# Optimization experiments

Hardware: AMD Instinct MI355X
Metric: run time of the kernel (lower is better)

Reference implementation:

```python
import jax, jax.numpy as jnp
from jax import lax
import numpy as np

D_MODEL = 2048
BATCH = 4
SEQ = 8192
DEPTH = 1
DEC_BATCH = 8
DEC_SEQ = 64
PAST_LEN = 2048

CHUNK = 64
EPS = 1e-6
M_EXPAND = 2
M_D_INNER = M_EXPAND * D_MODEL
M_HEAD_DIM = 64
M_N_HEADS = M_D_INNER // M_HEAD_DIM
M_N_GROUPS = 8
M_D_STATE = 128
M_D_CONV = 4
M_CONV_DIM = M_D_INNER + 2 * M_N_GROUPS * M_D_STATE
F_N_HEADS = 16
F_HEAD_DIM = 128
F_WIDTH = F_N_HEADS * F_HEAD_DIM
Q_BLOCK = 128
D_FF = 5504
FFN_CONV = 3
N_MOD = 6
IN_SIZES = (M_D_INNER, M_CONV_DIM, M_N_HEADS, F_WIDTH, F_WIDTH, F_WIDTH, F_N_HEADS, D_MODEL, D_MODEL)
IN_COLS = M_D_INNER + M_CONV_DIM + M_N_HEADS + 3 * F_WIDTH + F_N_HEADS + 2 * D_MODEL


def _rms(x):
    xf = x.astype(jnp.float32)
    return (xf * lax.rsqrt(jnp.mean(xf * xf, axis=-1, keepdims=True) + EPS)).astype(x.dtype)


def _split_cols(t, sizes):
    outs, off = [], 0
    for s in sizes:
        outs.append(t[..., off:off + s])
        off += s
    return outs


def _causal_dwconv(u, buf, w, b):
    width = w.shape[0]
    L = u.shape[1]
    up = jnp.concatenate([buf.astype(u.dtype), u], axis=1)
    y = b
    for j in range(width):
        y = y + up[:, j:j + L] * w[j]
    return y, up[:, L:]


def _ssd(x, dt, a, bm, cm, h0):
    bsz, L, H, P = x.shape
    G, N = bm.shape[2], bm.shape[3]
    Hg = H // G
    Q = min(CHUNK, L)
    nc = L // Q

    def to_chunks(t):
        return jnp.moveaxis(t.reshape((bsz, nc, Q) + t.shape[2:]), 1, 0)

    xs = (to_chunks(x.reshape(bsz, L, G, Hg, P)), to_chunks(dt.reshape(bsz, L, G, Hg)),
          to_chunks(bm), to_chunks(cm))
    causal = jnp.tril(jnp.ones((Q, Q), dtype=bool))
    a_g = a.astype(jnp.float32).reshape(G, Hg)

    def step(h, inp):
        xc, dtc, bc, cc = inp
        cum = jnp.cumsum(dtc.astype(jnp.float32) * a_g, axis=1)
        seg = cum[:, :, None] - cum[:, None, :]
        lmat = jnp.exp(jnp.where(causal[None, :, :, None, None], seg, -jnp.inf))
        xdt = xc * dtc[..., None]
        cb = jnp.einsum('bqgn,bsgn->bqsg', cc, bc)
        y = jnp.einsum('bqsg,bqsgh,bsghp->bqghp', cb, lmat, xdt)
        y = y + jnp.einsum('bqgn,bghpn->bqghp', cc, h) * jnp.exp(cum)[..., None]
        decay_end = jnp.exp(cum[:, -1:] - cum)
        h = h * jnp.exp(cum[:, -1])[..., None, None] + jnp.einsum('bsgn,bsgh,bsghp->bghpn', bc, decay_end, xdt)
        return h, y.astype(jnp.float32)

    h, ys = lax.scan(step, h0.astype(jnp.float32).reshape(bsz, G, Hg, P, N), xs)
    y = jnp.moveaxis(ys, 0, 1).reshape(bsz, L, H, P).astype(x.dtype)
    return y, h.reshape(bsz, H, P, N).astype(h0.dtype)


def _fox_attention(q, k, v, cum_q, cum_k, pos_q, pos_k):
    bsz, T, H, Dh = q.shape
    QB = min(Q_BLOCK, T)
    nb = T // QB
    scale = Dh ** -0.5
    ck = jnp.swapaxes(cum_k, 1, 2)

    def blocks(t):
        return jnp.moveaxis(t.reshape((bsz, nb, QB) + t.shape[2:]), 1, 0)

    def one(args):
        qi, cqi, pi = args
        s = jnp.einsum('bqhd,bkhd->bhqk', qi, k).astype(jnp.float32) * scale
        s = s + jnp.swapaxes(cqi, 1, 2)[..., None] - ck[:, :, None, :]
        mask = pos_k[None, :] <= pi[:, None]
        p = jax.nn.softmax(jnp.where(mask, s, -jnp.inf), axis=-1)
        return jnp.einsum('bhqk,bkhd->bqhd', p.astype(v.dtype), v)

    o = lax.map(one, (blocks(q), blocks(cum_q), pos_q.reshape(nb, QB)))
    return jnp.moveaxis(o, 0, 1).reshape(bsz, T, H, Dh)


def _layer(x, c, k_past, v_past, logf_past, ssm_h0, mconv_buf, ffn_buf, p):
    bsz, T, _ = x.shape
    p0 = k_past.shape[1]
    mod = jnp.einsum('bd,de->be', jax.nn.silu(c), p['w_ada']) + p['b_ada']
    sh1, sc1, g1, sh2, sc2, g2 = jnp.split(mod, N_MOD, axis=-1)
    h = _rms(x) * p['norm1_w'] * (1 + sc1[:, None]) + sh1[:, None]
    proj = jnp.einsum('btd,de->bte', h, p['w_in'])
    z, xbc, dt_raw, q, k, v, f_raw, gm_raw, gf_raw = _split_cols(proj, IN_SIZES)

    xbc, new_mconv = _causal_dwconv(xbc, mconv_buf, p['m_conv_w'], p['m_conv_b'])
    xbc = jax.nn.silu(xbc)
    xm, bm, cm = _split_cols(xbc, (M_D_INNER, M_N_GROUPS * M_D_STATE, M_N_GROUPS * M_D_STATE))
    xm = xm.reshape(bsz, T, M_N_HEADS, M_HEAD_DIM)
    dt = jax.nn.softplus(dt_raw + p['m_dt_bias'])
    a = -jnp.exp(p['m_a_log'])
    ym, new_h = _ssd(xm, dt, a, bm.reshape(bsz, T, M_N_GROUPS, M_D_STATE),
                     cm.reshape(bsz, T, M_N_GROUPS, M_D_STATE), ssm_h0)
    ym = (ym + xm * p['m_d'][:, None]).reshape(bsz, T, M_D_INNER) * jax.nn.silu(z)
    ym = _rms(ym.reshape(bsz, T, M_N_GROUPS, M_D_INNER // M_N_GROUPS)).reshape(bsz, T, M_D_INNER) * p['m_norm_w']
    ym = jnp.einsum('bte,ed->btd', ym, p['w_proj_m'])

    q = _rms(q.reshape(bsz, T, F_N_HEADS, F_HEAD_DIM)) * p['q_norm_w']
    k = _rms(k.reshape(bsz, T, F_N_HEADS, F_HEAD_DIM)) * p['k_norm_w']
    v = v.reshape(bsz, T, F_N_HEADS, F_HEAD_DIM)
    logf = jax.nn.log_sigmoid((f_raw + p['f_bias']).astype(jnp.float32))
    k_all = jnp.concatenate([k_past.astype(k.dtype), k], axis=1)
    v_all = jnp.concatenate([v_past.astype(v.dtype), v], axis=1)
    cum_all = jnp.cumsum(jnp.concatenate([logf_past.astype(jnp.float32), logf], axis=1), axis=1)
    pos_k = jnp.arange(p0 + T)
    yf = _fox_attention(q, k_all, v_all, cum_all[:, p0:], cum_all, p0 + jnp.arange(T), pos_k)
    yf = jnp.einsum('bte,ed->btd', yf.reshape(bsz, T, F_WIDTH), p['w_proj_f'])

    mix = jax.nn.sigmoid(gm_raw) * ym + jax.nn.sigmoid(gf_raw) * yf
    x = x + g1[:, None] * jnp.einsum('btd,de->bte', mix, p['w_out'])

    h2 = _rms(x) * p['norm2_w'] * (1 + sc2[:, None]) + sh2[:, None]
    u = jnp.einsum('btd,de->bte', h2, p['w_up'])
    u, new_ffn = _causal_dwconv(u, ffn_buf, p['ffn_conv_w'], p['ffn_conv_b'])
    ua, ub = _split_cols(u, (D_FF, D_FF))
    x = x + g2[:, None] * jnp.einsum('btf,fd->btd', jax.nn.silu(ua) * ub, p['w_down'])
    return x, k, v, logf.astype(x.dtype), new_h, new_mconv, new_ffn


def setup_inputs(seed: int = 0) -> dict:
    key = jax.random.key(seed)
    ks = iter(jax.random.split(key, 40))

    def nrm(shape, s=1.0):
        return s * jax.random.normal(next(ks), shape, jnp.float32)

    def uni(shape, lo, hi):
        return jax.random.uniform(next(ks), shape, jnp.float32, lo, hi)

    dt0 = jnp.exp(uni((DEPTH, M_N_HEADS), np.log(1e-3), np.log(1e-1)))
    return {
        "x_prompt": nrm((BATCH, SEQ, D_MODEL)),
        "x_sample": nrm((DEC_BATCH, DEC_SEQ, D_MODEL)),
        "c_prompt": nrm((BATCH, D_MODEL)),
        "c_sample": nrm((DEC_BATCH, D_MODEL)),
        "cache_fox_k": nrm((DEPTH, DEC_BATCH, PAST_LEN, F_N_HEADS, F_HEAD_DIM)),
        "cache_fox_v": nrm((DEPTH, DEC_BATCH, PAST_LEN, F_N_HEADS, F_HEAD_DIM)),
        "cache_fox_logf": jax.nn.log_sigmoid(2.0 + nrm((DEPTH, DEC_BATCH, PAST_LEN, F_N_HEADS))),
        "state_ssm": nrm((DEPTH, DEC_BATCH, M_N_HEADS, M_HEAD_DIM, M_D_STATE), 0.1),
        "state_mamba_conv": nrm((DEPTH, DEC_BATCH, M_D_CONV - 1, M_CONV_DIM)),
        "state_ffn_conv": nrm((DEPTH, DEC_BATCH, FFN_CONV - 1, 2 * D_FF)),
        "norm1_w": 1.0 + nrm((DEPTH, D_MODEL), 0.02),
        "norm2_w": 1.0 + nrm((DEPTH, D_MODEL), 0.02),
        "w_ada": nrm((DEPTH, D_MODEL, N_MOD * D_MODEL), 0.5 * D_MODEL ** -0.5),
        "b_ada": nrm((DEPTH, N_MOD * D_MODEL), 0.02),
        "w_in": nrm((DEPTH, D_MODEL, IN_COLS), D_MODEL ** -0.5),
        "m_conv_w": nrm((DEPTH, M_D_CONV, M_CONV_DIM), M_D_CONV ** -0.5),
        "m_conv_b": nrm((DEPTH, M_CONV_DIM), 0.02),
        "m_dt_bias": dt0 + jnp.log(-jnp.expm1(-dt0)),
        "m_a_log": jnp.log(uni((DEPTH, M_N_HEADS), 1.0, 16.0)),
        "m_d": 1.0 + nrm((DEPTH, M_N_HEADS), 0.02),
        "m_norm_w": 1.0 + nrm((DEPTH, M_D_INNER), 0.02),
        "f_bias": 2.0 + nrm((DEPTH, F_N_HEADS), 0.1),
        "q_norm_w": 1.0 + nrm((DEPTH, F_HEAD_DIM), 0.02),
        "k_norm_w": 1.0 + nrm((DEPTH, F_HEAD_DIM), 0.02),
        "w_proj_m": nrm((DEPTH, M_D_INNER, D_MODEL), M_D_INNER ** -0.5),
        "w_proj_f": nrm((DEPTH, F_WIDTH, D_MODEL), F_WIDTH ** -0.5),
        "w_out": nrm((DEPTH, D_MODEL, D_MODEL), D_MODEL ** -0.5),
        "w_up": nrm((DEPTH, D_MODEL, 2 * D_FF), D_MODEL ** -0.5),
        "ffn_conv_w": nrm((DEPTH, FFN_CONV, 2 * D_FF), FFN_CONV ** -0.5),
        "ffn_conv_b": nrm((DEPTH, 2 * D_FF), 0.02),
        "w_down": nrm((DEPTH, D_FF, D_MODEL), D_FF ** -0.5),
    }


def reference(x_prompt, x_sample, c_prompt, c_sample, cache_fox_k, cache_fox_v, cache_fox_logf,
              state_ssm, state_mamba_conv, state_ffn_conv, norm1_w, norm2_w, w_ada, b_ada, w_in,
              m_conv_w, m_conv_b, m_dt_bias, m_a_log, m_d, m_norm_w, f_bias, q_norm_w, k_norm_w,
              w_proj_m, w_proj_f, w_out, w_up, ffn_conv_w, ffn_conv_b, w_down):
    bp, dtp = x_prompt.shape[0], x_prompt.dtype
    xp, xs = x_prompt, x_sample
    outs_p = [[] for _ in range(6)]
# ... rest of the reference not shown
```

## Files before the change

### kernel.hip

```cpp
#include <hip/hip_runtime.h>
#include <hip/hip_cooperative_groups.h>
#include <hip/hip_bf16.h>
#include <cstdio>
#include <cstdint>
namespace cg = cooperative_groups;
namespace pg8 {
#define PG8_LAS __attribute__((address_space(3)))
typedef unsigned short bf16_t;
typedef short bf16x8 __attribute__((ext_vector_type(8)));
typedef float f32x4 __attribute__((ext_vector_type(4)));
typedef unsigned u32x4 __attribute__((ext_vector_type(4)));
constexpr int BM = 256, BK = 64, HALF = 128, HTB = HALF * BK * 2  , STAGE_BYTES = 8 * HTB, NXCD = 8, WGM = 8;

__host__ __device__ __forceinline__ int lds_byte(int r, int c) { const int st = (r >> 4) * 2 + (c >> 5), rr = r & 15, cc = c & 31, ob = rr * 64 + cc * 2; return st * 1024 + (ob ^ (((ob >> 9) & 1) << 5)); }
__host__ __device__ __forceinline__ void stage_rc(int b, int& R, int& C) { const int st = b / 1024, sb = b % 1024, swz = sb ^ (((sb >> 9) & 1) << 5); R = (st >> 1) * 16 + swz / 64; C = (st & 1) * 32 + (swz % 64) / 2; }
__host__ __device__ __forceinline__ int perm32(int rho) { const int n = rho >> 4, i = rho & 15; return 8 * (i >> 2) + 4 * n + (i & 3); }

struct Unit { int pm, pn; };
struct Gemm { const bf16_t* A; const bf16_t* Bt; int M, N, K; };

struct StaticOrder {
    int nM, nN, nwg, G, c;
    __host__ __device__ void init(int M, int N, int G_, int c_) { nM = M / BM; nN = N / BM; nwg = nM * nN; G = G_; c = c_; }
    __host__ __device__ bool next(int i, Unit& u) const {
// ... 320 lines not shown
        for (int d0 = 0; d0 < 8; ++d0) S.qr[d0] = load8<TIn>(nxt.Q + (size_t)(wid * QBLK + r32) * PITCH + d0 * 16 + hi * 8); }
    SBAR();
    finishSM(pA0, pA1, alA, l_reg, pa0, pa1, pa2, pa3); SBAR();
    if constexpr (F32) {
#pragma unroll
        for (int e = 8; e < 16; ++e) S.tq[e] = *(const f32x4*)QROW(e); SBAR(); }
#undef QROW
    pv_tile<0, SK>(o, vb0, pa0, pa1, pa2, pa3, ACT(even ? NT - 2 : NT - 1));
    if (even) { MASKT(pB0, pB1, NT - 1); partialSM(pB0, pB1, m_reg, mnB, alB); __syncthreads(); RESC(alB);
        finishSM(pB0, pB1, alB, l_reg, pa0, pa1, pa2, pa3); SBAR(); pv_tile<1, SK>(o, vb0, pa0, pa1, pa2, pa3, ACT(NT - 1)); }
    SBAR(); SEAM_K0();
    if (hi == 0) li_l[r32] = l_reg; asm volatile("s_waitcnt lgkmcnt(0)" ::: "memory");
    float rli[16];
#pragma unroll
    for (int r = 0; r < 16; ++r) rli[r] = __builtin_amdgcn_rcpf(li_l[crow(r, hi)]);
    int tidE = tid; asm volatile("" : "+v"(tidE));
    const int widE = __builtin_amdgcn_readfirstlane(tidE >> 6), r32E = tidE & 31, hiE = (tidE >> 5) & 1;
    TOut* Ow = cur.O + (size_t)(widE * QBLK) * PITCH; const bool wval = widE * QBLK < cur.nvalid;
    if (wval) {
#pragma unroll
    for (int r = 0; r < 16; ++r) { const int orow = crow(r, hiE);
#pragma unroll
        for (int d0 = 0; d0 < 4; ++d0) { const float v = o[d0][r] * rli[r];
            if constexpr (same_t<TOut, float>::v) { Ow[(size_t)orow * PITCH + d0 * 32 + r32E] = v; }
            else { const float vn = __shfl_xor(v, 1);
                   if ((r32E & 1) == 0) *(unsigned*)(Ow + (size_t)orow * PITCH + d0 * 32 + r32E) = cvtpk(v, vn); } } } }
    if constexpr (F32) {
#pragma unroll
        for (int d0 = 0; d0 < 8; ++d0) S.qr[d0] = pack8(S.tq[2 * d0], S.tq[2 * d0 + 1]); }
    __syncthreads();
#undef RESC
#undef KBASE
#undef ACT
#undef MASKT
#undef SEAM_K0
#undef HALF_STEP
}
#undef ROW
#undef VMW
#undef VMWN
#undef SLOAD_H
#undef GLDS
#undef SWRITE_HK
#undef SWRITE_HV
#undef SWRITE_H
#undef SLOAD_F
#undef SWRITE_KF
#undef SWRITE_VF

}
typedef unsigned short u16;
typedef float f32x4 __attribute__((ext_vector_type(4)));
typedef unsigned u32x4 __attribute__((ext_vector_type(4)));
typedef unsigned u32x2 __attribute__((ext_vector_type(2)));
typedef short bf16x8 __attribute__((ext_vector_type(8)));
constexpr int DM = 2048, TP = 8192, NBP = 4, NBS = 8, TS = 64, PAST = 2048, SKVS = PAST + TS;
constexpr int MP = NBP * TP, MS_ = NBS * TS, M = MP + MS_;
constexpr int DI = 4096, CD = 6144, NH = 64, DFF = 5504, DFF2 = 11008, NIN = 20560;
constexpr int NMOD = 12288;
constexpr float EPS = 1e-6f, LOG2E = 1.4426950408889634f;
constexpr int HALF_ROWS = 16640;
constexpr size_t O_YP = 0, O_YS = O_YP + (size_t)MP * DM, O_KP = O_YS + (size_t)MS_ * DM, O_VP = O_KP + (size_t)MP * DM,
    O_LFP = O_VP + (size_t)MP * DM, O_SSMP = O_LFP + (size_t)MP * 16, O_MCP = O_SSMP + (size_t)NBP * 64 * 64 * 128, O_FCP = O_MCP + (size_t)NBP * 3 * CD,
    O_KS = O_FCP + (size_t)NBP * 2 * DFF2, O_VS = O_KS + (size_t)MS_ * DM, O_LFS = O_VS + (size_t)MS_ * DM, O_SSMS = O_LFS + (size_t)MS_ * 16,
    O_MCS = O_SSMS + (size_t)NBS * 64 * 64 * 128, O_FCS = O_MCS + (size_t)NBS * 3 * CD, O_END = O_FCS + (size_t)NBS * 2 * DFF2;
constexpr size_t MiB = 1u << 20;
constexpr size_t W_MOD = 0, W_BIASP = 1 * MiB, W_BIASS = 3 * MiB, W_HALO = 5 * MiB,
    W_WUP = 8 * MiB, W_WDN = 51 * MiB, W_H = 73 * MiB, W_WIN = 203 * MiB, W_WPM = 284 * MiB, W_WPF = 300 * MiB, W_WOUT = 308 * MiB,
    W_SMALL = 316 * MiB, W_R = 349 * MiB,
    W_XBC = W_R, W_Z = W_R + 390 * MiB, W_GM = W_R, W_GF = W_R + 130 * MiB, W_Q = W_R + 260 * MiB, W_K = W_Q + 130 * MiB, W_V = W_K + 130 * MiB,
    W_U = 203 * MiB, W_G = 553 * MiB, W_END = 999 * MiB;
static_assert((size_t)M * DM * 2 == 130 * MiB && (size_t)M * CD * 2 == 390 * MiB && (size_t)M * DI * 2 == 260 * MiB, "sizes");
static_assert(W_U + (size_t)HALF_ROWS * DFF2 * 2 <= W_G && W_G + (size_t)M * DFF * 2 <= 1024 * MiB, "ffn map");
static_assert(W_SMALL + (size_t)M * 256 * 4 <= W_R, "small map");

struct Prm { const float* in[31]; float* out; unsigned char* ws; };
typedef const __attribute__((address_space(4))) Prm* KPrm;
struct Ctx { int tid, bid, G; };
enum { I_XP = 0, I_XS, I_CP, I_CS, I_CK, I_CV, I_CLF, I_SSM, I_MCV, I_FCV, I_N1W, I_N2W, I_WADA, I_BADA, I_WIN, I_MCW, I_MCB, I_DTB, I_ALOG, I_MD, I_MNW,
       I_FB, I_QNW, I_KNW, I_WPM, I_WPF, I_WOUT, I_WUP, I_FCW, I_FCB, I_WDN };

__device__ __forceinline__ float bflo(unsigned w) { return __uint_as_float(w << 16); }
__device__ __forceinline__ float bfhi(unsigned w) { return __uint_as_float(w & 0xffff0000u); }
__device__ __forceinline__ unsigned pk2(float lo, float hi) { return pg8::cvt_pk_bf16(lo, hi); }
__device__ __forceinline__ u16 f2bf(float f) { return (u16)(pk2(f, 0.f) & 0xffffu); }
__device__ __forceinline__ void unpack8(u32x4 w, float* v) { v[0] = bflo(w.x); v[1] = bfhi(w.x); v[2] = bflo(w.y); v[3] = bfhi(w.y); v[4] = bflo(w.z); v[5] = bfhi(w.z); v[6] = bflo(w.w); v[7] = bfhi(w.w); }
__device__ __forceinline__ u32x4 pack8f(const float* v) { u32x4 w; w.x = pk2(v[0], v[1]); w.y = pk2(v[2], v[3]); w.z = pk2(v[4], v[5]); w.w = pk2(v[6], v[7]); return w; }
__device__ __forceinline__ float bfel(const u32x4& w, int e) { const unsigned x = w[e >> 1]; return (e & 1) ? bfhi(x) : bflo(x); }
__device__ __forceinline__ float sigmoidf_(float x) { return 1.f / (1.f + __expf(-x)); }
__device__ __forceinline__ float siluf_(float x) { return x / (1.f + __expf(-x)); }
__device__ __forceinline__ float wave_sum(float v) {
#pragma unroll
    for (int o = 1; o < 64; o <<= 1) v += __shfl_xor(v, o);
    return v;
}
__device__ __forceinline__ int mod_row(int row) { return row < MP ? (row >> 13) : 4 + ((row - MP) >> 6); }

struct Epi {
    static constexpr bool PERM = true, AFTER_DRAIN = false;
    int mode;
    u16* d0; u16* d1; u16* d2; int t1, t2, p0, p1, p2, f32seg2;
    const float* xp; const float* xs; float* y; const float* mod; u16* gbuf; const u16* gf;
    __device__ __forceinline__ void operator()(const f32x4 (&acc)[2][2][4][2], const pg8::Unit& u, int wr, int wc, int fr, int fq) const {
        const int rl = u.pm * 256 + wr * 64 + fr, cl = wc * 32 + 8 * fq;
        if (mode == 0) {
            u16* base; int pitch, ct; bool f32o = false;
            if (u.pn < t1) { base = d0; pitch = p0; ct = u.pn; } else if (u.pn < t2) { base = d1; pitch = p1; ct = u.pn - t1; } else { base = d2; pitch = p2; ct = u.pn - t2; f32o = (f32seg2 != 0); }
            if (!f32o) {
#pragma unroll
                for (int ai = 0; ai < 2; ++ai)
#pragma unroll
                    for (int m = 0; m < 4; ++m) { u16* rp = base + (size_t)(rl + ai * 128 + m * 16) * pitch + ct * 256 + cl;
#pragma unroll
                        for (int bj = 0; bj < 2; ++bj) { const f32x4 v0 = acc[ai][bj][m][0], v1 = acc[ai][bj][m][1]; u32x4 w; w.x = pk2(v0[0], v0[1]); w.y = pk2(v0[2], v0[3]); w.z = pk2(v1[0], v1[1]); w.w = pk2(v1[2], v1[3]);
                            *(u32x4*)(rp + bj * 128) = w; } }
            } else {
                float* fb = (float*)base;
#pragma unroll
                for (int ai = 0; ai < 2; ++ai)
#pragma unroll
                    for (int m = 0; m < 4; ++m) { float* rp = fb + (size_t)(rl + ai * 128 + m * 16) * pitch + ct * 256 + cl;
#pragma unroll
                        for (int bj = 0; bj < 2; ++bj) { *(f32x4*)(rp + bj * 128) = acc[ai][bj][m][0]; *(f32x4*)(rp + bj * 128 + 4) = acc[ai][bj][m][1]; } }
            }
        } else if (mode == 1 || mode == 2) {
#pragma unroll
            for (int ai = 0; ai < 2; ++ai)
#pragma unroll
                for (int m = 0; m < 4; ++m) { const size_t off = (size_t)(rl + ai * 128 + m * 16) * DM + u.pn * 256 + cl;
#pragma unroll
                    for (int bj = 0; bj < 2; ++bj) { const f32x4 v0 = acc[ai][bj][m][0], v1 = acc[ai][bj][m][1];
                        float a[8] = {v0[0], v0[1], v0[2], v0[3], v1[0], v1[1], v1[2], v1[3]}, g[8], o[8];
                        unpack8(*(const u32x4*)(gbuf + off + bj * 128), g);
                        if (mode == 1) {
#pragma unroll
                            for (int e = 0; e < 8; ++e) o[e] = sigmoidf_(g[e]) * a[e];
                        } else { float f[8]; unpack8(*(const u32x4*)(gf + off + bj * 128), f);
#pragma unroll
                            for (int e = 0; e < 8; ++e) o[e] = g[e] + sigmoidf_(f[e]) * a[e]; }
                        *(u32x4*)(gbuf + off + bj * 128) = pack8f(o); } }
        } else {
#pragma unroll
            for (int ai = 0; ai < 2; ++ai) {
                const int mb = (u.pm < 128) ? (u.pm >> 5) : (4 + (u.pm - 128) * 4 + ai * 2 + wr);
                const float* gp = mod + (size_t)mb * NMOD + (mode == 3 ? 4096 : 10240) + u.pn * 256 + cl;
                f32x4 gv[2][2];
#pragma unroll
                for (int bj = 0; bj < 2; ++bj) { gv[bj][0] = *(const f32x4*)(gp + bj * 128); gv[bj][1] = *(const f32x4*)(gp + bj * 128 + 4); }
#pragma unroll
                for (int m = 0; m < 4; ++m) { const int row = rl + ai * 128 + m * 16; const size_t off = (size_t)row * DM + u.pn * 256 + cl;
                    const float* xr = (mode == 3) ? ((row < MP) ? xp + off : xs + (off - (size_t)MP * DM)) : (const float*)(y + off);
#pragma unroll
                    for (int bj = 0; bj < 2; ++bj) { const f32x4 b0 = *(const f32x4*)(xr + bj * 128), b1 = *(const f32x4*)(xr + bj * 128 + 4);
                        *(f32x4*)(y + off + bj * 128) = b0 + gv[bj][0] * acc[ai][bj][m][0]; *(f32x4*)(y + off + bj * 128 + 4) = b1 + gv[bj][1] * acc[ai][bj][m][1]; } }
            }
        }
    }
};

__device__ __forceinline__ int map_in(int n) {
    if (n < 4096) return 6144 + n;
    if (n < 10240) return n - 4096;
    if (n < 10304) return 10240 + (n - 10240);
    if (n < 12352) return 14592 + (n - 10304);
    if (n < 14400) return 16640 + (n - 12352);
    if (n < 16448) return 18688 + (n - 14400);
    if (n < 16464) return 10304 + (n - 16448);
// ... 57 lines not shown
#pragma unroll
                for (int q = 0; q < 16; ++q) s += red[(q * 12 + b) * 32 + col];
                mod[b * NMOD + item * 32 + col] = s; }
            __syncthreads();
        }
    }
    {
        u16* Ks = (u16*)p->out; u16* Vs = Ks + (size_t)NBS * SKVS * DM;
        const size_t tot8 = (size_t)NBS * PAST * DM / 8, gt = (size_t)cx.bid * 512 + tid, GT = (size_t)G * 512;
        for (size_t i = gt; i < 2 * tot8; i += GT) { const int which = i >= tot8; const size_t j = i - (which ? tot8 : 0);
            const size_t sb = j / ((size_t)PAST * 256), rem = j % ((size_t)PAST * 256), row = rem >> 8, c8 = rem & 255;
            const float* src = p->in[which ? I_CV : I_CK] + ((sb * PAST + row) * DM + c8 * 8);
            const f32x4 a = *(const f32x4*)src, b = *(const f32x4*)(src + 4);
            u32x4 o; o.x = pk2(a[0], a[1]); o.y = pk2(a[2], a[3]); o.z = pk2(b[0], b[1]); o.w = pk2(b[2], b[3]);
            *(u32x4*)((which ? Vs : Ks) + ((sb * SKVS + row) * DM + c8 * 8)) = o; }
    }
}
__device__ __forceinline__ void phase_norm(KPrm p, const Ctx cx, int which) {
    const int tid = cx.tid, lane = tid & 63, wid = tid >> 6;
    const int gw = cx.bid * 8 + wid, NGW = cx.G * 8;
    const float* mod = (const float*)(p->ws + W_MOD); u16* H = (u16*)(p->ws + W_H);
    const float* nw = p->in[which ? I_N2W : I_N1W];
    const int osh = which ? 6144 : 0, osc = which ? 8192 : 2048;
    for (int row = gw; row < M; row += NGW) {
        const float* xr = which ? (p->out + (size_t)row * DM) : ((row < MP) ? p->in[I_XP] + (size_t)row * DM : p->in[I_XS] + (size_t)(row - MP) * DM);
        const float* mr = mod + (size_t)mod_row(row) * NMOD;
        f32x4 v[8]; float ss = 0.f;
#pragma unroll
        for (int j = 0; j < 8; ++j) { v[j] = ((const f32x4*)xr)[lane + 64 * j]; ss += (v[j][0] * v[j][0] + v[j][1] * v[j][1]) + (v[j][2] * v[j][2] + v[j][3] * v[j][3]); }
        const float rs = rsqrtf(wave_sum(ss) * (1.f / DM) + EPS);
#pragma unroll
        for (int j = 0; j < 8; ++j) { const int col = 4 * (lane + 64 * j);
            const f32x4 w = *(const f32x4*)(nw + col), sc = *(const f32x4*)(mr + osc + col), sh = *(const f32x4*)(mr + osh + col);
            const f32x4 o = v[j] * rs * w * (sc + 1.f) + sh;
            u32x2 q; q.x = pk2(o[0], o[1]); q.y = pk2(o[2], o[3]);
            *(u32x2*)(H + (size_t)row * DM + col) = q; }
    }
}
__device__ __forceinline__ void phase_conv(KPrm p, const Ctx cx) {
    const u16* XBC = (const u16*)(p->ws + W_XBC); u16* ACT = (u16*)(p->out + O_KP);
    const float* cw = p->in[I_MCW]; const float* cb = p->in[I_MCB];
    constexpr int NCG = CD / 8, RB = 16, NRB = M / RB;
    const long gt = (long)cx.bid * 512 + cx.tid, GT = (long)cx.G * 512;
    for (long it = gt; it < (long)NCG * NRB; it += GT) {
        const int cgi = (int)(it % NCG), rb = (int)(it / NCG), c0 = cgi * 8, r0 = rb * RB;
        float w[4][8], bs[8];
#pragma unroll
        for (int j = 0; j < 4; ++j) { const f32x4 a0 = *(const f32x4*)(cw + j * CD + c0), a1 = *(const f32x4*)(cw + j * CD + c0 + 4);
#pragma unroll
            for (int e = 0; e < 4; ++e) { w[j][e] = a0[e]; w[j][4 + e] = a1[e]; } }
        { const f32x4 a0 = *(const f32x4*)(cb + c0), a1 = *(const f32x4*)(cb + c0 + 4);
#pragma unroll
          for (int e = 0; e < 4; ++e) { bs[e] = a0[e]; bs[4 + e] = a1[e]; } }
        float h[3][8];
        const bool smp = r0 >= MP; const int tb = smp ? ((r0 - MP) & 63) : (r0 & (TP - 1));
        if (tb == 0) {
            if (smp) { const float* s = p->in[I_MCV] + (size_t)((r0 - MP) >> 6) * 3 * CD + c0;
#pragma unroll
                for (int k = 0; k < 3; ++k)
#pragma unroll
                    for (int e = 0; e < 8; ++e) h[k][e] = s[k * CD + e];
            } else {
#pragma unroll
                for (int k = 0; k < 3; ++k)
#pragma unroll
                    for (int e = 0; e < 8; ++e) h[k][e] = 0.f; }
        } else {
#pragma unroll
            for (int k = 0; k < 3; ++k) unpack8(*(const u32x4*)(XBC + (size_t)(r0 - 3 + k) * CD + c0), h[k]);
        }
#pragma unroll 4
        for (int i = 0; i < RB; ++i) { float u[8], o[8]; unpack8(*(const u32x4*)(XBC + (size_t)(r0 + i) * CD + c0), u);
#pragma unroll
            for (int e = 0; e < 8; ++e) { const float v = bs[e] + w[0][e] * h[0][e] + w[1][e] * h[1][e] + w[2][e] * h[2][e] + w[3][e] * u[e];
                o[e] = siluf_(v); h[0][e] = h[1][e]; h[1][e] = h[2][e]; h[2][e] = u[e]; }
            *(u32x4*)(ACT + (size_t)(r0 + i) * CD + c0) = pack8f(o); }
    }
}
constexpr int SXP = 72, SNP = 136, SYP = 68;
constexpr int L_XT = 0, L_CN = L_XT + 64 * SXP * 2, L_BN = L_CN + 64 * SNP * 2, L_BWT = L_BN + 64 * SNP * 2, L_MS = L_BWT + 128 * SXP * 2, L_HS = L_MS + 64 * SXP * 2,
              L_YS = L_HS + 64 * SNP * 2, L_DT = L_YS + 64 * SYP * 4, L_CUM = L_DT + 256, L_SSD_END = L_CUM + 256;
static_assert(L_SSD_END <= 131072, "ssd lds");
__device__ __forceinline__ void phase_ssd(KPrm p, const Ctx cx, unsigned char* lds) {
    const int tid = cx.tid, lane = tid & 63, wid = tid >> 6, quad = lane >> 4, l15 = lane & 15;
    u16* XT = (u16*)(lds + L_XT); u16* CN = (u16*)(lds + L_CN); u16* BN = (u16*)(lds + L_BN); u16* BWT = (u16*)(lds + L_BWT);
    u16* MSm = (u16*)(lds + L_MS); u16* HS = (u16*)(lds + L_HS); float* YS = (float*)(lds + L_YS); float* DT = (float*)(lds + L_DT); float* CUM = (float*)(lds + L_CUM);
    const u16* XBC = (const u16*)(p->out + O_KP);     u16* Z = (u16*)(p->ws + W_Z); const float* SM = (const float*)(p->ws + W_SMALL);
    const int cg8 = tid & 31, tq = tid >> 5, cgx = tid & 7, tx = tid >> 3;
    const int pb = wid >> 1;
    for (int ch = cx.bid; ch < 256 + 512; ch += cx.G) {
        const bool smp = ch >= 256; int b, hd, nc; long rowbase;
        if (!smp) { b = ch >> 6; hd = ch & 63; nc = TP / 64; rowbase = (long)b * TP; } else { const int su = ch - 256; b = su >> 6; hd = su & 63; nc = 1; rowbase = MP + (long)b * TS; }
        const int g = hd >> 3;
        const float a_h = -__expf(p->in[I_ALOG][hd]), dtb = p->in[I_DTB][hd], Dh = p->in[I_MD][hd];
        const int bccol = (cg8 < 16) ? (4096 + g * 128 + cg8 * 8) : (5120 + g * 128 + (cg8 - 16) * 8);
        const int xcol = hd * 64 + cgx * 8;
        f32x4 st[4];
        const int st_off = (pb * 16 + quad * 4) * 128 + (4 * (wid & 1)) * 16 + l15, hs_off = (pb * 16 + quad * 4) * SNP + (4 * (wid & 1)) * 16 + l15;
        { const float* sin_ = p->in[I_SSM] + ((size_t)b * 64 + hd) * 64 * 128 + st_off;
#pragma unroll
          for (int i = 0; i < 4; ++i)
#pragma unroll
            for (int j = 0; j < 4; ++j) st[i][j] = smp ? sin_[j * 128 + i * 16] : 0.f; }
        __syncthreads();
        { u16* hp_ = HS + hs_off;
#pragma unroll
          for (int i = 0; i < 4; ++i)
#pragma unroll
            for (int j = 0; j < 4; ++j) hp_[j * SNP + i * 16] = f2bf(st[i][j]); }
        u32x4 rbc[4], rx, zn; float dtr = 0.f;
#define SSD_LOADS(cc) do { const int t0_ = (cc) * 64; \
            const u16* pb_ = XBC + (rowbase + t0_ + 4 * tq) * (long)CD + bccol; const u16* px_ = XBC + (rowbase + t0_ + tx) * (long)CD + xcol; \
            asm volatile("" : "+v"(pb_), "+v"(px_));     \
            _Pragma("unroll") for (int i = 0; i < 4; ++i) rbc[i] = *(const u32x4*)(pb_ + i * CD); \
            rx = *(const u32x4*)px_; \
            zn = *(const u32x4*)(Z + (size_t)(rowbase + t0_ + tx) * DI + xcol); \
            if (wid == 0) dtr = SM[(size_t)(rowbase + t0_ + lane) * 256 + hd]; } while (0)
        SSD_LOADS(0);
        for (int c = 0; c < nc; ++c) {
            const long r0 = rowbase + (long)c * 64;
            const u32x4 zw = zn;
            if (wid == 0) {
                const float dr = dtr + dtb; const float dtv = dr > 20.f ? dr : log1pf(__expf(dr));
                float x = dtv * a_h;
#pragma unroll
                for (int o = 1; o < 64; o <<= 1) { const float y = __shfl_up(x, o); if (lane >= o) x += y; }
                DT[lane] = dtv; CUM[lane] = x;
            }
            __syncthreads();
            const float cum_end = CUM[63];
            {
                u16* NAT = (cg8 < 16) ? BN : CN; const int nc0 = (cg8 & 15) * 8;
#pragma unroll
                for (int ii = 0; ii < 4; ++ii) *(u32x4*)(NAT + (4 * tq + ii) * SNP + nc0) = rbc[ii];
                if (cg8 < 16) {
                    float wg[4];
#pragma unroll
                    for (int ii = 0; ii < 4; ++ii) { const int t = 4 * tq + ii; wg[ii] = DT[t] * __expf(cum_end - CUM[t]); }
#pragma unroll
                    for (int e = 0; e < 8; ++e) { u32x2 q; q.x = pk2(bfel(rbc[0], e) * wg[0], bfel(rbc[1], e) * wg[1]); q.y = pk2(bfel(rbc[2], e) * wg[2], bfel(rbc[3], e) * wg[3]);
                        *(u32x2*)(BWT + (nc0 + e) * SXP + 4 * tq) = q; }
                }
            }
            float xv[8]; unpack8(rx, xv);
#pragma unroll
            for (int e = 0; e < 8; ++e) XT[(cgx * 8 + e) * SXP + tx] = (u16)((e & 1) ? (rx[e >> 1] >> 16) : (rx[e >> 1] & 0xffffu));
            __syncthreads();
            if (c + 1 < nc) SSD_LOADS(c + 1);
            {
                const int ti = wid >> 1;
#pragma unroll
                for (int s2 = 0; s2 < 2; ++s2) { const int si = 2 * (wid & 1) + s2; f32x4 gacc = {0.f, 0.f, 0.f, 0.f};
                    if (si <= ti) {
#pragma unroll
                        for (int kk = 0; kk < 4; ++kk) { const bf16x8 av = *(const bf16x8*)(CN + (ti * 16 + l15) * SNP + kk * 32 + quad * 8), bv = *(const bf16x8*)(BN + (si * 16 + l15) * SNP + kk * 32 + quad * 8);
                            gacc = __builtin_amdgcn_mfma_f32_16x16x32_bf16(av, bv, gacc, 0, 0, 0); } }
                    const int s = si * 16 + l15; const float cs = CUM[s], ds = DT[s];
#pragma unroll
                    for (int j = 0; j < 4; ++j) { const int t = ti * 16 + quad * 4 + j; const float val = (s <= t) ? gacc[j] * __expf(CUM[t] - cs) * ds : 0.f; MSm[t * SXP + s] = f2bf(val); } }
            }
            __syncthreads();
            {
                const int ti = wid >> 1;
#pragma unroll
                for (int p2 = 0; p2 < 2; ++p2) { const int pi = 2 * (wid & 1) + p2; f32x4 y = {0.f, 0.f, 0.f, 0.f};
#pragma unroll
                    for (int kk = 0; kk < 4; ++kk) { const bf16x8 av = *(const bf16x8*)(CN + (ti * 16 + l15) * SNP + kk * 32 + quad * 8), bv = *(const bf16x8*)(HS + (pi * 16 + l15) * SNP + kk * 32 + quad * 8);
                        y = __builtin_amdgcn_mfma_f32_16x16x32_bf16(av, bv, y, 0, 0, 0); }
#pragma unroll
                    for (int j = 0; j < 4; ++j) y[j] *= __expf(CUM[ti * 16 + quad * 4 + j]);
#pragma unroll
                    for (int kk = 0; kk < 2; ++kk) { const bf16x8 av = *(const bf16x8*)(MSm + (ti * 16 + l15) * SXP + kk * 32 + quad * 8), bv = *(const bf16x8*)(XT + (pi * 16 + l15) * SXP + kk * 32 + quad * 8);
                        y = __builtin_amdgcn_mfma_f32_16x16x32_bf16(av, bv, y, 0, 0, 0); }
#pragma unroll
                    for (int j = 0; j < 4; ++j) YS[(ti * 16 + quad * 4 + j) * SYP + pi * 16 + l15] = y[j]; }
                const float dec = __expf(cum_end);
#pragma unroll
                for (int i = 0; i < 4; ++i) { const int nb = 4 * (wid & 1) + i; st[i] = st[i] * dec;
#pragma unroll
                    for (int kk = 0; kk < 2; ++kk) { const bf16x8 av = *(const bf16x8*)(XT + (pb * 16 + l15) * SXP + kk * 32 + quad * 8), bv = *(const bf16x8*)(BWT + (nb * 16 + l15) * SXP + kk * 32 + quad * 8);
                        st[i] = __builtin_amdgcn_mfma_f32_16x16x32_bf16(av, bv, st[i], 0, 0, 0); } }
            }
            __syncthreads();
            { u16* hp_ = HS + hs_off;
#pragma unroll
              for (int i = 0; i < 4; ++i)
#pragma unroll
                for (int j = 0; j < 4; ++j) hp_[j * SNP + i * 16] = f2bf(st[i][j]); }
            {
                const f32x4 y0 = *(const f32x4*)(YS + tx * SYP + cgx * 8), y1 = *(const f32x4*)(YS + tx * SYP + cgx * 8 + 4);
                float zf[8], o[8]; unpack8(zw, zf);
#pragma unroll
                for (int e = 0; e < 8; ++e) { const float yv = (e < 4 ? y0[e & 3] : y1[e & 3]) + Dh * xv[e]; o[e] = yv * siluf_(zf[e]); }
                *(u32x4*)(Z + (size_t)(r0 + tx) * DI + xcol) = pack8f(o);
            }
        }
#undef SSD_LOADS
        float* so = p->out + (smp ? O_SSMS : O_SSMP) + ((size_t)b * 64 + hd) * 64 * 128 + st_off;
#pragma unroll
        for (int i = 0; i < 4; ++i)
#pragma unroll
            for (int j = 0; j < 4; ++j) so[j * 128 + i * 16] = st[i][j];
        __syncthreads();
    }
}
__device__ __forceinline__ float logsig_(float f) { return fminf(f, 0.f) - log1pf(__expf(-fabsf(f))); }
__device__ __forceinline__ void phase_gn(KPrm p, const Ctx cx) {
    const int tid = cx.tid, lane = tid & 63, wid = tid >> 6;
    const int gw = cx.bid * 8 + wid, NGW = cx.G * 8;
    const float* SM = (const float*)(p->ws + W_SMALL);
    if (gw < 192) {
        if (gw < 64) { const int b = gw >> 4, h = gw & 15; const float fb = p->in[I_FB][h];
            float* bias = (float*)(p->ws + W_BIASP) + (size_t)(b * 16 + h) * TP; float* lo = p->out + O_LFP;
            const int tb = lane * 128; float s = 0.f;
            for (int i = 0; i < 128; ++i) s += logsig_(SM[(size_t)(b * TP + tb + i) * 256 + 64 + h] + fb);
            float inc = s;
#pragma unroll
            for (int o = 1; o < 64; o <<= 1) { const float y = __shfl_up(inc, o); if (lane >= o) inc += y; }
            float run = inc - s;
            for (int i = 0; i < 128; ++i) { const float lf = logsig_(SM[(size_t)(b * TP + tb + i) * 256 + 64 + h] + fb); run += lf;
                lo[(size_t)(b * TP + tb + i) * 16 + h] = lf; bias[tb + i] = -run * LOG2E; }
        } else { const int u = gw - 64, sb = u >> 4, h = u & 15; const float fb = p->in[I_FB][h];
            float* bias = (float*)(p->ws + W_BIASS) + (size_t)(sb * 16 + h) * SKVS; float* lo = p->out + O_LFS;
            const int tb = lane * 33; float s = 0.f;
            for (int i = 0; i < 33; ++i) { const int pos = tb + i;
                s += (pos < PAST) ? p->in[I_CLF][(size_t)(sb * PAST + pos) * 16 + h] : logsig_(SM[(size_t)(MP + sb * TS + pos - PAST) * 256 + 64 + h] + fb); }
            float inc = s;
#pragma unroll
            for (int o = 1; o < 64; o <<= 1) { const float y = __shfl_up(inc, o); if (lane >= o) inc += y; }
            float run = inc - s;
            for (int i = 0; i < 33; ++i) { const int pos = tb + i; float lf;
                if (pos < PAST) lf = p->in[I_CLF][(size_t)(sb * PAST + pos) * 16 + h];
                else { lf = logsig_(SM[(size_t)(MP + sb * TS + pos - PAST) * 256 + 64 + h] + fb); lo[(size_t)(sb * TS + pos - PAST) * 16 + h] = lf; }
                run += lf; bias[pos] = -run * LOG2E; }
        }
    }
    {
        const u16* XBC = (const u16*)(p->ws + W_XBC);
        const int gt = cx.bid * 512 + tid, GT = cx.G * 512;
        for (int i = gt; i < 12 * 3 * CD; i += GT) { const int bb = i / (3 * CD), r = (i / CD) % 3, c = i % CD;
            if (bb < 4) p->out[O_MCP + i] = bflo(XBC[(size_t)(bb * TP + TP - 3 + r) * CD + c]);
            else p->out[O_MCS + (i - 4 * 3 * CD)] = bflo(XBC[(size_t)(MP + (bb - 4) * TS + TS - 3 + r) * CD + c]); }
    }
    u16* Z = (u16*)(p->ws + W_Z); const float* mnw = p->in[I_MNW];
    for (int row = gw; row < M; row += NGW) {
#pragma unroll 2
        for (int i = 0; i < 8; ++i) { const int col = i * 512 + lane * 8; u16* zp = Z + (size_t)row * DI + col;
            float v[8]; unpack8(*(const u32x4*)zp, v); float ss = 0.f;
#pragma unroll
            for (int e = 0; e < 8; ++e) ss += v[e] * v[e];
            const float rs = rsqrtf(wave_sum(ss) * (1.f / 512.f) + EPS);
            const f32x4 w0 = *(const f32x4*)(mnw + col), w1 = *(const f32x4*)(mnw + col + 4);
#pragma unroll
            for (int e = 0; e < 8; ++e) v[e] = v[e] * rs * (e < 4 ? w0[e & 3] : w1[e & 3]);
            *(u32x4*)zp = pack8f(v); }
    }
}
__device__ __forceinline__ void phase_qk(KPrm p, const Ctx cx) {
    const int tid = cx.tid, lane = tid & 63, wid = tid >> 6;
    const int gw = cx.bid * 8 + wid, NGW = cx.G * 8;
    u16* Q = (u16*)(p->ws + W_Q); u16* K = (u16*)(p->ws + W_K); const u16* V = (const u16*)(p->ws + W_V);
    u16* Ks = (u16*)p->out; u16* Vs = Ks + (size_t)NBS * SKVS * DM;
    const float QS = 0.08838834764831845f * LOG2E;
    const int hc = (lane & 15) * 8;
    const f32x4 qw0 = *(const f32x4*)(p->in[I_QNW] + hc), qw1 = *(const f32x4*)(p->in[I_QNW] + hc + 4), kw0 = *(const f32x4*)(p->in[I_KNW] + hc), kw1 = *(const f32x4*)(p->in[I_KNW] + hc + 4);
    for (int row = gw; row < M; row += NGW) {
        const bool smp = row >= MP;
        float* ko = smp ? p->out + O_KS + (size_t)(row - MP) * DM : p->out + O_KP + (size_t)row * DM;
        float* vo = smp ? p->out + O_VS + (size_t)(row - MP) * DM : p->out + O_VP + (size_t)row * DM;
        size_t srow = 0; if (smp) { const int sb = (row - MP) >> 6, t = (row - MP) & 63; srow = (size_t)(sb * SKVS + PAST + t) * DM; }
#pragma unroll
        for (int it = 0; it < 4; ++it) { const int col = it * 512 + lane * 8; const size_t off = (size_t)row * DM + col;
            float v[8], ss;
            unpack8(*(const u32x4*)(Q + off), v); ss = 0.f;
#pragma unroll
            for (int e = 0; e < 8; ++e) ss += v[e] * v[e];
            ss += __shfl_xor(ss, 1); ss += __shfl_xor(ss, 2); ss += __shfl_xor(ss, 4); ss += __shfl_xor(ss, 8);
            float rs = rsqrtf(ss * (1.f / 128.f) + EPS) * QS;
#pragma unroll
            for (int e = 0; e < 8; ++e) v[e] = v[e] * rs * (e < 4 ? qw0[e & 3] : qw1[e & 3]);
// ... 195 lines not shown
```

Measured before the change: 9.727 ms.

## Restructure SSD chunk loop: DPP scan, fewer barriers, merged MFMA phases, deferred Z store

The per-chunk loop of the Mamba SSD phase is reorganised. Every wave now computes the dt cumsum with DPP row operations plus readlane, so the wave-0-only scan and its following barrier are gone. The C·H state-readout MFMAs move into the same phase as the C·B scores, with operands preloaded into registers. The next state is written to LDS in the same phase as the y/state MFMAs, and __syncthreads is replaced by a barrier that waits only on LDS traffic. The gated output store to Z is delayed by one chunk so it overlaps the next chunk's loads. The bf16 pack now uses a builtin conversion and __logf. The risks are more register pressure from the preloaded operand arrays, and a possible hazard because global stores are no longer covered by vmcnt at the barriers.

```diff
diff --git a/kernel.hip b/kernel.hip
--- a/kernel.hip
+++ b/kernel.hip
@@ -426,7 +426,8 @@
 
 __device__ __forceinline__ float bflo(unsigned w) { return __uint_as_float(w << 16); }
 __device__ __forceinline__ float bfhi(unsigned w) { return __uint_as_float(w & 0xffff0000u); }
-__device__ __forceinline__ unsigned pk2(float lo, float hi) { return pg8::cvt_pk_bf16(lo, hi); }
+typedef float f32x2_t __attribute__((ext_vector_type(2))); typedef __bf16 bf16x2_t __attribute__((ext_vector_type(2)));
+__device__ __forceinline__ unsigned pk2(float lo, float hi) { f32x2_t v = {lo, hi}; bf16x2_t b = __builtin_convertvector(v, bf16x2_t); return __builtin_bit_cast(unsigned, b); }
 __device__ __forceinline__ u16 f2bf(float f) { return (u16)(pk2(f, 0.f) & 0xffffu); }
 __device__ __forceinline__ void unpack8(u32x4 w, float* v) { v[0] = bflo(w.x); v[1] = bfhi(w.x); v[2] = bflo(w.y); v[3] = bfhi(w.y); v[4] = bflo(w.z); v[5] = bfhi(w.z); v[6] = bflo(w.w); v[7] = bfhi(w.w); }
 __device__ __forceinline__ u32x4 pack8f(const float* v) { u32x4 w; w.x = pk2(v[0], v[1]); w.y = pk2(v[2], v[3]); w.z = pk2(v[4], v[5]); w.w = pk2(v[6], v[7]); return w; }
@@ -650,7 +651,7 @@
               L_YS = L_HS + 64 * SNP * 2, L_DT = L_YS + 64 * SYP * 4, L_CUM = L_DT + 256, L_SSD_END = L_CUM + 256;
 static_assert(L_SSD_END <= 131072, "ssd lds");
 __device__ __forceinline__ void phase_ssd(KPrm p, const Ctx cx, unsigned char* lds) {
-    const int tid = cx.tid, lane = tid & 63, wid = tid >> 6, quad = lane >> 4, l15 = lane & 15;
+    const int tid = cx.tid, lane = tid & 63, wid = __builtin_amdgcn_readfirstlane(tid >> 6), quad = lane >> 4, l15 = lane & 15;
     u16* XT = (u16*)(lds + L_XT); u16* CN = (u16*)(lds + L_CN); u16* BN = (u16*)(lds + L_BN); u16* BWT = (u16*)(lds + L_BWT);
     u16* MSm = (u16*)(lds + L_MS); u16* HS = (u16*)(lds + L_HS); float* YS = (float*)(lds + L_YS); float* DT = (float*)(lds + L_DT); float* CUM = (float*)(lds + L_CUM);
     const u16* XBC = (const u16*)(p->out + O_KP);     u16* Z = (u16*)(p->ws + W_Z); const float* SM = (const float*)(p->ws + W_SMALL);
@@ -676,35 +677,36 @@
           for (int i = 0; i < 4; ++i)
 #pragma unroll
             for (int j = 0; j < 4; ++j) hp_[j * SNP + i * 16] = f2bf(st[i][j]); }
-        u32x4 rbc[4], rx, zn; float dtr = 0.f;
+        u32x4 rbc[4], rx, zn, pend = {0u, 0u, 0u, 0u}; float dtr = 0.f;
 #define SSD_LOADS(cc) do { const int t0_ = (cc) * 64; \
             const u16* pb_ = XBC + (rowbase + t0_ + 4 * tq) * (long)CD + bccol; const u16* px_ = XBC + (rowbase + t0_ + tx) * (long)CD + xcol; \
             asm volatile("" : "+v"(pb_), "+v"(px_));     \
             _Pragma("unroll") for (int i = 0; i < 4; ++i) rbc[i] = *(const u32x4*)(pb_ + i * CD); \
             rx = *(const u32x4*)px_; \
             zn = *(const u32x4*)(Z + (size_t)(rowbase + t0_ + tx) * DI + xcol); \
-            if (wid == 0) dtr = SM[(size_t)(rowbase + t0_ + lane) * 256 + hd]; } while (0)
+            dtr = SM[(size_t)(rowbase + t0_ + lane) * 256 + hd]; } while (0)
+#define LBAR() do { asm volatile("s_waitcnt lgkmcnt(0)" ::: "memory"); __builtin_amdgcn_s_barrier(); asm volatile("" ::: "memory"); } while (0)
         SSD_LOADS(0);
         for (int c = 0; c < nc; ++c) {
             const long r0 = rowbase + (long)c * 64;
             const u32x4 zw = zn;
-            if (wid == 0) {
-                const float dr = dtr + dtb; const float dtv = dr > 20.f ? dr : log1pf(__expf(dr));
-                float x = dtv * a_h;
-#pragma unroll
-                for (int o = 1; o < 64; o <<= 1) { const float y = __shfl_up(x, o); if (lane >= o) x += y; }
-                DT[lane] = dtv; CUM[lane] = x;
-            }
-            __syncthreads();
-            const float cum_end = CUM[63];
+            float cum_end;
+            { const float dr = dtr + dtb; const float dtv = dr > 20.f ? dr : __logf(1.f + __expf(dr));
+              float x = dtv * a_h;
+#define DPP_ADD(ctrl, rmask) x += __int_as_float(__builtin_amdgcn_update_dpp(0, __float_as_int(x), ctrl, rmask, 0xf, true))
+              DPP_ADD(0x111, 0xf); DPP_ADD(0x112, 0xf); DPP_ADD(0x114, 0xf); DPP_ADD(0x118, 0xf);
+              DPP_ADD(0x142, 0xa);
+              DPP_ADD(0x143, 0xc);
+#undef DPP_ADD
+              DT[lane] = dtv; CUM[lane] = x; cum_end = __int_as_float(__builtin_amdgcn_readlane(__float_as_int(x), 63)); }
             {
                 u16* NAT = (cg8 < 16) ? BN : CN; const int nc0 = (cg8 & 15) * 8;
 #pragma unroll
                 for (int ii = 0; ii < 4; ++ii) *(u32x4*)(NAT + (4 * tq + ii) * SNP + nc0) = rbc[ii];
                 if (cg8 < 16) {
-                    float wg[4];
-#pragma unroll
-                    for (int ii = 0; ii < 4; ++ii) { const int t = 4 * tq + ii; wg[ii] = DT[t] * __expf(cum_end - CUM[t]); }
+                    float wg[4]; const f32x4 dt4 = *(const f32x4*)(DT + 4 * tq), cu4 = *(const f32x4*)(CUM + 4 * tq);
+#pragma unroll
+                    for (int ii = 0; ii < 4; ++ii) wg[ii] = dt4[ii] * __expf(cum_end - cu4[ii]);
 #pragma unroll
                     for (int e = 0; e < 8; ++e) { u32x2 q; q.x = pk2(bfel(rbc[0], e) * wg[0], bfel(rbc[1], e) * wg[1]); q.y = pk2(bfel(rbc[2], e) * wg[2], bfel(rbc[3], e) * wg[3]);
                         *(u32x2*)(BWT + (nc0 + e) * SXP + 4 * tq) = q; }
@@ -713,57 +715,78 @@
             float xv[8]; unpack8(rx, xv);
 #pragma unroll
             for (int e = 0; e < 8; ++e) XT[(cgx * 8 + e) * SXP + tx] = (u16)((e & 1) ? (rx[e >> 1] >> 16) : (rx[e >> 1] & 0xffffu));
-            __syncthreads();
+            LBAR();
+            if (c > 0) *(u32x4*)(Z + (size_t)(r0 - 64 + tx) * DI + xcol) = pend;
             if (c + 1 < nc) SSD_LOADS(c + 1);
+            const int ti = wid >> 1;
+            f32x4 yo[2];
             {
-                const int ti = wid >> 1;
-#pragma unroll
-                for (int s2 = 0; s2 < 2; ++s2) { const int si = 2 * (wid & 1) + s2; f32x4 gacc = {0.f, 0.f, 0.f, 0.f};
-                    if (si <= ti) {
-#pragma unroll
-                        for (int kk = 0; kk < 4; ++kk) { const bf16x8 av = *(const bf16x8*)(CN + (ti * 16 + l15) * SNP + kk * 32 + quad * 8), bv = *(const bf16x8*)(BN + (si * 16 + l15) * SNP + kk * 32 + quad * 8);
-                            gacc = __builtin_amdgcn_mfma_f32_16x16x32_bf16(av, bv, gacc, 0, 0, 0); } }
-                    const int s = si * 16 + l15; const float cs = CUM[s], ds = DT[s];
-#pragma unroll
-                    for (int j = 0; j < 4; ++j) { const int t = ti * 16 + quad * 4 + j; const float val = (s <= t) ? gacc[j] * __expf(CUM[t] - cs) * ds : 0.f; MSm[t * SXP + s] = f2bf(val); } }
+                bf16x8 ca[4], bb[2][4], hb[2][4];
+#pragma unroll
+                for (int kk = 0; kk < 4; ++kk) ca[kk] = *(const bf16x8*)(CN + (ti * 16 + l15) * SNP + kk * 32 + quad * 8);
+#pragma unroll
+                for (int s2 = 0; s2 < 2; ++s2)
+#pragma unroll
+                    for (int kk = 0; kk < 4; ++kk) { bb[s2][kk] = *(const bf16x8*)(BN + ((2 * (wid & 1) + s2) * 16 + l15) * SNP + kk * 32 + quad * 8);
+                        hb[s2][kk] = *(const bf16x8*)(HS + ((2 * (wid & 1) + s2) * 16 + l15) * SNP + kk * 32 + quad * 8); }
+                const f32x4 ct4 = *(const f32x4*)(CUM + ti * 16 + quad * 4);
+                float cs[2], ds[2];
+#pragma unroll
+                for (int s2 = 0; s2 < 2; ++s2) { const int sx = (2 * (wid & 1) + s2) * 16 + l15; cs[s2] = CUM[sx]; ds[s2] = DT[sx]; }
+                f32x4 ga[2] = {{0.f, 0.f, 0.f, 0.f}, {0.f, 0.f, 0.f, 0.f}}; yo[0] = (f32x4){0.f, 0.f, 0.f, 0.f}; yo[1] = (f32x4){0.f, 0.f, 0.f, 0.f};
+#pragma unroll
+                for (int kk = 0; kk < 4; ++kk) {
+                    ga[0] = __builtin_amdgcn_mfma_f32_16x16x32_bf16(ca[kk], bb[0][kk], ga[0], 0, 0, 0); ga[1] = __builtin_amdgcn_mfma_f32_16x16x32_bf16(ca[kk], bb[1][kk], ga[1], 0, 0, 0);
+                    yo[0] = __builtin_amdgcn_mfma_f32_16x16x32_bf16(ca[kk], hb[0][kk], yo[0], 0, 0, 0); yo[1] = __builtin_amdgcn_mfma_f32_16x16x32_bf16(ca[kk], hb[1][kk], yo[1], 0, 0, 0); }
+#pragma unroll
+                for (int s2 = 0; s2 < 2; ++s2) { const int s_ = (2 * (wid & 1) + s2) * 16 + l15;
+#pragma unroll
+                    for (int j = 0; j < 4; ++j) { const int t = ti * 16 + quad * 4 + j; const float msk = (s_ <= t) ? ds[s2] : 0.f;
+                        const float val = ga[s2][j] * __expf(fminf(ct4[j] - cs[s2], 0.f)) * msk; MSm[t * SXP + s_] = f2bf(val); } }
+#pragma unroll
+                for (int p2 = 0; p2 < 2; ++p2)
+#pragma unroll
+                    for (int j = 0; j < 4; ++j) yo[p2][j] *= __expf(ct4[j]);
             }
-            __syncthreads();
+            LBAR();
             {
-                const int ti = wid >> 1;
-#pragma unroll
-                for (int p2 = 0; p2 < 2; ++p2) { const int pi = 2 * (wid & 1) + p2; f32x4 y = {0.f, 0.f, 0.f, 0.f};
-#pragma unroll
-                    for (int kk = 0; kk < 4; ++kk) { const bf16x8 av = *(const bf16x8*)(CN + (ti * 16 + l15) * SNP + kk * 32 + quad * 8), bv = *(const bf16x8*)(HS + (pi * 16 + l15) * SNP + kk * 32 + quad * 8);
-                        y = __builtin_amdgcn_mfma_f32_16x16x32_bf16(av, bv, y, 0, 0, 0); }
-#pragma unroll
-                    for (int j = 0; j < 4; ++j) y[j] *= __expf(CUM[ti * 16 + quad * 4 + j]);
-#pragma unroll
-                    for (int kk = 0; kk < 2; ++kk) { const bf16x8 av = *(const bf16x8*)(MSm + (ti * 16 + l15) * SXP + kk * 32 + quad * 8), bv = *(const bf16x8*)(XT + (pi * 16 + l15) * SXP + kk * 32 + quad * 8);
-                        y = __builtin_amdgcn_mfma_f32_16x16x32_bf16(av, bv, y, 0, 0, 0); }
-#pragma unroll
-                    for (int j = 0; j < 4; ++j) YS[(ti * 16 + quad * 4 + j) * SYP + pi * 16 + l15] = y[j]; }
+                bf16x8 ma[2], xa[2], xb[2][2], wb[4][2];
+#pragma unroll
+                for (int kk = 0; kk < 2; ++kk) { ma[kk] = *(const bf16x8*)(MSm + (ti * 16 + l15) * SXP + kk * 32 + quad * 8); xa[kk] = *(const bf16x8*)(XT + (pb * 16 + l15) * SXP + kk * 32 + quad * 8);
+#pragma unroll
+                    for (int p2 = 0; p2 < 2; ++p2) xb[p2][kk] = *(const bf16x8*)(XT + ((2 * (wid & 1) + p2) * 16 + l15) * SXP + kk * 32 + quad * 8);
+#pragma unroll
+                    for (int i = 0; i < 4; ++i) wb[i][kk] = *(const bf16x8*)(BWT + ((4 * (wid & 1) + i) * 16 + l15) * SXP + kk * 32 + quad * 8); }
                 const float dec = __expf(cum_end);
 #pragma unroll
-                for (int i = 0; i < 4; ++i) { const int nb = 4 * (wid & 1) + i; st[i] = st[i] * dec;
-#pragma unroll
-                    for (int kk = 0; kk < 2; ++kk) { const bf16x8 av = *(const bf16x8*)(XT + (pb * 16 + l15) * SXP + kk * 32 + quad * 8), bv = *(const bf16x8*)(BWT + (nb * 16 + l15) * SXP + kk * 32 + quad * 8);
-                        st[i] = __builtin_amdgcn_mfma_f32_16x16x32_bf16(av, bv, st[i], 0, 0, 0); } }
+                for (int i = 0; i < 4; ++i) st[i] = st[i] * dec;
+#pragma unroll
+                for (int kk = 0; kk < 2; ++kk) {
+                    yo[0] = __builtin_amdgcn_mfma_f32_16x16x32_bf16(ma[kk], xb[0][kk], yo[0], 0, 0, 0); yo[1] = __builtin_amdgcn_mfma_f32_16x16x32_bf16(ma[kk], xb[1][kk], yo[1], 0, 0, 0);
+#pragma unroll
+                    for (int i = 0; i < 4; ++i) st[i] = __builtin_amdgcn_mfma_f32_16x16x32_bf16(xa[kk], wb[i][kk], st[i], 0, 0, 0); }
+#pragma unroll
+                for (int p2 = 0; p2 < 2; ++p2)
+#pragma unroll
+                    for (int j = 0; j < 4; ++j) YS[(ti * 16 + quad * 4 + j) * SYP + (2 * (wid & 1) + p2) * 16 + l15] = yo[p2][j];
+                u16* hp_ = HS + hs_off;
+#pragma unroll
+                for (int i = 0; i < 4; ++i)
+#pragma unroll
+                    for (int j = 0; j < 4; ++j) hp_[j * SNP + i * 16] = f2bf(st[i][j]);
             }
-            __syncthreads();
-            { u16* hp_ = HS + hs_off;
-#pragma unroll
-              for (int i = 0; i < 4; ++i)
-#pragma unroll
-                for (int j = 0; j < 4; ++j) hp_[j * SNP + i * 16] = f2bf(st[i][j]); }
+            LBAR();
             {
                 const f32x4 y0 = *(const f32x4*)(YS + tx * SYP + cgx * 8), y1 = *(const f32x4*)(YS + tx * SYP + cgx * 8 + 4);
                 float zf[8], o[8]; unpack8(zw, zf);
 #pragma unroll
                 for (int e = 0; e < 8; ++e) { const float yv = (e < 4 ? y0[e & 3] : y1[e & 3]) + Dh * xv[e]; o[e] = yv * siluf_(zf[e]); }
-                *(u32x4*)(Z + (size_t)(r0 + tx) * DI + xcol) = pack8f(o);
+                pend = pack8f(o);
             }
         }
+        *(u32x4*)(Z + (size_t)(rowbase + (long)(nc - 1) * 64 + tx) * DI + xcol) = pend;
 #undef SSD_LOADS
+#undef LBAR
         float* so = p->out + (smp ? O_SSMS : O_SSMP) + ((size_t)b * 64 + hd) * 64 * 128 + st_off;
 #pragma unroll
         for (int i = 0; i < 4; ++i)
```

Measured after the change: 9.575 ms. Within noise of the previous version (-1.6%).
